# Kernel optimization log

Hardware: AMD Instinct MI355X
Metric: run time of the kernel (lower is better)

## Reference

```python
import math
import jax
import jax.numpy as jnp
from jax import lax

D_MODEL = 1024
BATCH = 8
SEQ = 4096
DEPTH = 4

GRID_W = 64
CTX_LEN = 256
N_EVEN = (DEPTH + 1) // 2
N_ODD = DEPTH // 2
EPS = 1e-6
NEG_INF = -1e30

MLA_HEADS = D_MODEL // 128
MLA_NOPE = 64
MLA_ROPE = 32
MLA_V = 64
MLA_QK = MLA_NOPE + MLA_ROPE
MLA_Q_RANK = 256
MLA_KV_RANK = 128
MLA_WIDTH = MLA_HEADS * MLA_V
MLA_SCALE = 1.0 / math.sqrt(MLA_QK)
ROPE_BASE = 10000.0
Q_BLOCK = 128

S5_CH = 16
S5_GROUPS = D_MODEL // 32
S5_WIDTH = S5_GROUPS * S5_CH
S5_STATE = 64
S5_DT_MIN = 0.001
S5_DT_MAX = 0.1

EV_S1 = MLA_Q_RANK
EV_S2 = EV_S1 + MLA_KV_RANK
EV_S3 = EV_S2 + MLA_ROPE
EV_S4 = EV_S3 + MLA_WIDTH
EV_S5 = EV_S4 + S5_WIDTH
EVEN_IN = EV_S5 + S5_WIDTH

NA_HEADS = D_MODEL // 64
NA_DH = 64
NA_WIDTH = NA_HEADS * NA_DH
NA_KH = 8
NA_KW = 16
NA_SCALE = 1.0 / math.sqrt(NA_DH)
ODD_IN = 4 * NA_WIDTH


def rmsnorm(x, g):
    xf = x.astype(jnp.float32)
    y = xf * lax.rsqrt(jnp.mean(xf * xf, axis=-1, keepdims=True) + EPS)
    return (y * g.astype(jnp.float32)).astype(x.dtype)


def softmax_f32(s):
    return jax.nn.softmax(s.astype(jnp.float32), axis=-1)


def axial_rope_tables(n_tok):
    t = jnp.arange(n_tok, dtype=jnp.int32)
    row = (t // GRID_W).astype(jnp.float32)
    col = (t % GRID_W).astype(jnp.float32)
    nf = MLA_ROPE // 4
    freqs = ROPE_BASE ** (-jnp.arange(nf, dtype=jnp.float32) / nf)
    ar = row[:, None] * freqs
    ac = col[:, None] * freqs
    cos = jnp.concatenate([jnp.cos(ar), jnp.cos(ar), jnp.cos(ac), jnp.cos(ac)], axis=-1)
    sin = jnp.concatenate([jnp.sin(ar), jnp.sin(ar), jnp.sin(ac), jnp.sin(ac)], axis=-1)
    return cos, sin


def apply_axial_rope(x, cos, sin):
    x4 = x.reshape(x.shape[:-1] + (2, 2, MLA_ROPE // 4))
    rot = jnp.stack([-x4[..., 1, :], x4[..., 0, :]], axis=-2).reshape(x.shape)
    return (x * cos + rot * sin).astype(x.dtype)


def mla_project(z, q_norm, kv_norm, w_uq, w_ukv):
    B, L, _ = z.shape
    q = (rmsnorm(z[..., :EV_S1], q_norm) @ w_uq).reshape(B, L, MLA_HEADS, MLA_QK)
    kv = (rmsnorm(z[..., EV_S1:EV_S2], kv_norm) @ w_ukv).reshape(B, L, MLA_HEADS, MLA_NOPE + MLA_V)
    k_rope = z[..., EV_S2:EV_S3]
    return q[..., :MLA_NOPE], q[..., MLA_NOPE:], kv[..., :MLA_NOPE], k_rope, kv[..., MLA_NOPE:]


def mla_scores(qn, qr, kn, kr):
    return (jnp.einsum('bqhd,bkhd->bhqk', qn, kn) + jnp.einsum('bqhr,bkr->bhqk', qr, kr)) * MLA_SCALE


def mla_latent_attention(qn, qr, kn_all, kr_all, v_all):
    B, L, H, _ = qn.shape
    nblk = L // Q_BLOCK
    qn_b = qn.reshape(B, nblk, Q_BLOCK, H, MLA_NOPE).transpose(1, 0, 2, 3, 4)
    qr_b = qr.reshape(B, nblk, Q_BLOCK, H, MLA_ROPE).transpose(1, 0, 2, 3, 4)

    def step(args):
        qn_i, qr_i = args
        p = softmax_f32(mla_scores(qn_i, qr_i, kn_all, kr_all)).astype(v_all.dtype)
        return jnp.einsum('bhqk,bkhd->bqhd', p, v_all)

    o = lax.map(step, (qn_b, qr_b))
    return o.transpose(1, 0, 2, 3, 4).reshape(B, L, MLA_WIDTH)


def s5_discretise(lam_re, lam_im, log_dt, b_re, b_im):
    dt = jnp.exp(log_dt)[:, None]
    lr = jnp.minimum(lam_re, -1e-4)
    li = lam_im
    mag = jnp.exp(lr * dt)
    lbr = mag * jnp.cos(li * dt)
    lbi = mag * jnp.sin(li * dt)
    den = lr * lr + li * li
    nr = lbr - 1.0
    k_re = (nr * lr + lbi * li) / den
    k_im = (lbi * lr - nr * li) / den
    bb_re = k_re[..., None] * b_re - k_im[..., None] * b_im
    bb_im = k_re[..., None] * b_im + k_im[..., None] * b_re
    return lbr, lbi, bb_re, bb_im


def _complex_affine_combine(e1, e2):
    a1r, a1i, b1r, b1i = e1
    a2r, a2i, b2r, b2i = e2
    return (a1r * a2r - a1i * a2i,
            a1r * a2i + a1i * a2r,
            a2r * b1r - a2i * b1i + b2r,
            a2r * b1i + a2i * b1r + b2i)


def s5_scan(u, lbr, lbi, bb_re, bb_im, h0):
    bu_re = jnp.einsum('blgh,gph->blgp', u, bb_re)
    bu_im = jnp.einsum('blgh,gph->blgp', u, bb_im)
    if h0 is not None:
        h0r, h0i = h0
        bu_re = bu_re.at[:, 0].add(lbr * h0r - lbi * h0i)
        bu_im = bu_im.at[:, 0].add(lbr * h0i + lbi * h0r)
    L = u.shape[1]
    a_re = jnp.broadcast_to(lbr[None, None], (1, L) + lbr.shape)
    a_im = jnp.broadcast_to(lbi[None, None], (1, L) + lbi.shape)
    _, _, x_re, x_im = lax.associative_scan(_complex_affine_combine, (a_re, a_im, bu_re, bu_im), axis=1)
    return x_re, x_im


def s5_readout(x_re, x_im, c_re, c_im):
    return jnp.einsum('blgp,ghp->blgh', x_re, c_re) - jnp.einsum('blgp,ghp->blgh', x_im, c_im)


def s5_bidirectional(u_lat, u_ctx, need_ctx, lam_re, lam_im, log_dt, b_re, b_im, c_re, c_im, d_skip):
    f32 = jnp.float32
    B, L, _ = u_lat.shape
    Lc = u_ctx.shape[1]
    ul = u_lat.astype(f32).reshape(B, L, S5_GROUPS, S5_CH)
    uc = u_ctx.astype(f32).reshape(B, Lc, S5_GROUPS, S5_CH)
    d = d_skip.astype(f32).reshape(S5_GROUPS, S5_CH)
    y_lat = ul * d
    y_ctx = uc * d
    for di in range(2):
        rev = di == 1
        lbr, lbi, bbr, bbi = s5_discretise(lam_re[di].astype(f32), lam_im[di].astype(f32),
                                           log_dt[di].astype(f32), b_re[di].astype(f32), b_im[di].astype(f32))
        ucd = jnp.flip(uc, axis=1) if rev else uc
        uld = jnp.flip(ul, axis=1) if rev else ul
        xc_re, xc_im = s5_scan(ucd, lbr, lbi, bbr, bbi, None)
        xl_re, xl_im = s5_scan(uld, lbr, lbi, bbr, bbi, (xc_re[:, -1], xc_im[:, -1]))
        cr = c_re[di].astype(f32)
        ci = c_im[di].astype(f32)
        yl = s5_readout(xl_re, xl_im, cr, ci)
        y_lat = y_lat + (jnp.flip(yl, axis=1) if rev else yl)
        if need_ctx:
            yc = s5_readout(xc_re, xc_im, cr, ci)
            y_ctx = y_ctx + (jnp.flip(yc, axis=1) if rev else yc)
    y_lat = y_lat.reshape(B, L, S5_WIDTH).astype(u_lat.dtype)
    y_ctx = y_ctx.reshape(B, Lc, S5_WIDTH).astype(u_ctx.dtype) if need_ctx else None
    return y_lat, y_ctx


def s5_glu(y, w_glu, b_glu):
    a = jax.nn.gelu(y) @ w_glu + b_glu
    return a[..., :S5_WIDTH] * jax.nn.sigmoid(a[..., S5_WIDTH:])


def even_mixer(h, hc, need_ctx, cos, sin, w_in, q_norm, kv_norm, w_uq, w_ukv,
               lam_re, lam_im, log_dt, b_re, b_im, c_re, c_im, d_skip, w_glu, b_glu, w_out):
    B, L, _ = h.shape
    Lc = hc.shape[1]
    z = h @ w_in
    zc = hc @ w_in
    qn, qr, kn, kr, v = mla_project(z, q_norm, kv_norm, w_uq, w_ukv)
    qn_c, qr_c, kn_c, kr_c, v_c = mla_project(zc, q_norm, kv_norm, w_uq, w_ukv)
    qr = apply_axial_rope(qr, cos[None, :, None, :], sin[None, :, None, :])
    kr = apply_axial_rope(kr, cos[None], sin[None])
    kn_all = jnp.concatenate([kn_c, kn], axis=1)
    kr_all = jnp.concatenate([kr_c, kr], axis=1)
    v_all = jnp.concatenate([v_c, v], axis=1)
    o_mla = mla_latent_attention(qn, qr, kn_all, kr_all, v_all)
    y_s5, y_s5_c = s5_bidirectional(z[..., EV_S4:EV_S5], zc[..., EV_S4:EV_S5], need_ctx,
                                    lam_re, lam_im, log_dt, b_re, b_im, c_re, c_im, d_skip)
    branch = jnp.concatenate([o_mla * jax.nn.silu(z[..., EV_S3:EV_S4]),
                              s5_glu(y_s5, w_glu, b_glu) * jax.nn.silu(z[..., EV_S5:])], axis=-1)
    out = branch @ w_out
    if not need_ctx:
        return out, None
    p_c = softmax_f32(mla_scores(qn_c, qr_c, kn_c, kr_c)).astype(v_c.dtype)
    o_c = jnp.einsum('bhqk,bkhd->bqhd', p_c, v_c).reshape(B, Lc, MLA_WIDTH)
    branch_c = jnp.concatenate([o_c * jax.nn.silu(zc[..., EV_S3:EV_S4]),
                                s5_glu(y_s5_c, w_glu, b_glu) * jax.nn.silu(zc[..., EV_S5:])], axis=-1)
    return out, branch_c @ w_out


def odd_mixer(h, hc, need_ctx, w_in, rpb, w_out):
    B, L, _ = h.shape
    Lc = hc.shape[1]
    rows = L // GRID_W
    kh = min(NA_KH, rows)
    nk = kh * GRID_W
    z = (h @ w_in).reshape(B, L, 4, NA_HEADS, NA_DH)
    q, k, v = z[:, :, 0], z[:, :, 1], z[:, :, 2]
    gate = z[:, :, 3].reshape(B, L, NA_WIDTH)
    zc = (hc @ w_in).reshape(B, Lc, 4, NA_HEADS, NA_DH)
    qc, kc, vc = zc[:, :, 0], zc[:, :, 1], zc[:, :, 2]
    gate_c = zc[:, :, 3].reshape(B, Lc, NA_WIDTH)

    qg = q.reshape(B, rows, GRID_W, NA_HEADS, NA_DH).transpose(1, 0, 2, 3, 4)
    kg = k.reshape(B, rows, GRID_W, NA_HEADS, NA_DH)
    vg = v.reshape(B, rows, GRID_W, NA_HEADS, NA_DH)
    col = jnp.arange(GRID_W, dtype=jnp.int32)
    cs = jnp.clip(col - NA_KW // 2, 0, GRID_W - NA_KW)
    col_mask = (col[None, :] >= cs[:, None]) & (col[None, :] < cs[:, None] + NA_KW)
    win_mask = jnp.tile(col_mask, (1, kh))
    dc_idx = jnp.clip(col[None, :] - col[:, None] + NA_KW - 1, 0, 2 * NA_KW - 2)

    def row_step(args):
        q_row, r = args
        rs = jnp.clip(r - kh // 2, 0, rows - kh)
        k_blk = lax.dynamic_slice_in_dim(kg, rs, kh, axis=1).reshape(B, nk, NA_HEADS, NA_DH)
        v_blk = lax.dynamic_slice_in_dim(vg, rs, kh, axis=1).reshape(B, nk, NA_HEADS, NA_DH)
        dr_idx = rs + jnp.arange(kh, dtype=jnp.int32) - r + NA_KH - 1
        bias = rpb[:, dr_idx][:, :, dc_idx]
        bias = bias.transpose(0, 2, 1, 3).reshape(NA_HEADS, GRID_W, nk)
        s_win = jnp.einsum('bqhd,bkhd->bhqk', q_row, k_blk) * NA_SCALE + bias
        s_win = jnp.where(win_mask, s_win.astype(jnp.float32), NEG_INF)
        s_ctx = (jnp.einsum('bqhd,bkhd->bhqk', q_row, kc) * NA_SCALE).astype(jnp.float32)
        p = softmax_f32(jnp.concatenate([s_win, s_ctx], axis=-1)).astype(v_blk.dtype)
        return (jnp.einsum('bhqk,bkhd->bqhd', p[..., :nk], v_blk)
                + jnp.einsum('bhqk,bkhd->bqhd', p[..., nk:], vc))

    o = lax.map(row_step, (qg, jnp.arange(rows, dtype=jnp.int32)))
# ... rest of the reference not shown
```

## Files before the change

### kernel.hip

```cpp
#include <hip/hip_runtime.h>
#include <hip/hip_cooperative_groups.h>
#include <cstdio>
#include <cstdint>
#include <cmath>
namespace cg = cooperative_groups;

#define LAS __attribute__((address_space(3)))
#define GASP __attribute__((address_space(1)))
template <class T> __device__ __forceinline__ T* gptr(const void* p) { return (T*)(GASP T*)(T*)p; }
typedef unsigned short bf16_t;
typedef short bf16x8 __attribute__((ext_vector_type(8)));
typedef float f32x4 __attribute__((ext_vector_type(4)));
typedef float f32x2 __attribute__((ext_vector_type(2)));
typedef unsigned u32x4 __attribute__((ext_vector_type(4)));
typedef unsigned u32x2 __attribute__((ext_vector_type(2)));

constexpr int DM = 1024, NB = 8, SEQ = 4096, CTXL = 256;
constexpr int MLAT = NB * SEQ, MCTX = NB * CTXL, MROWS = MLAT + MCTX;
constexpr int EVEN_IN = 1952, EVEN_INP = 2048;
constexpr int EV_S1 = 256, EV_S2 = 384, EV_S3 = 416, EV_S4 = 928, EV_S5 = 1440;
constexpr int NCH = 136, NCHP = 1280, NCHR = NB * NCH;
constexpr float EPS = 1e-6f;

constexpr size_t MiB = 1u << 20;
// ... 370 lines not shown
#undef PG8_MMA
#undef PG8_WAIT_V
#undef PG8_WAIT_L
#undef PG8_BAR
#undef PG8_SCHED
}
}

#define XB_TMO      128
#define XB_XCNT(j)  (256  + 64 * (j))
#define XB_XSUB(j)  (1280 + 64 * (j))
#define XB_XGEN(j)  (2304 + 64 * (j))
#define XB_TOP      3328
#define XB_TOPGEN   3392
#define XCD_BAR_WORDS 3456
#define XB_SPIN_CAP (1u << 22)
__device__ __forceinline__ unsigned xb_ld(unsigned* p)              { return __hip_atomic_load(p, __ATOMIC_RELAXED, __HIP_MEMORY_SCOPE_AGENT); }
__device__ __forceinline__ unsigned xb_add(unsigned* p, unsigned v) { return __hip_atomic_fetch_add(p, v, __ATOMIC_RELAXED, __HIP_MEMORY_SCOPE_AGENT); }
__device__ __forceinline__ unsigned xb_xcc_id() { return (unsigned)__builtin_amdgcn_s_getreg((3 << 11) | 20) & 0xFu; }
#define XB_SPIN(cond, bar) do { unsigned _sp = 0; while (cond) { __builtin_amdgcn_s_sleep(1); \
    if ((++_sp & 255u) == 0u) { if (xb_ld(&(bar)[XB_TMO])) break; if (_sp > XB_SPIN_CAP) { atomicAdd(&(bar)[XB_TMO], 1u); break; } } } } while (0)
struct XcdBarrier { unsigned* bar; unsigned x; volatile LAS unsigned* st; };
__device__ __forceinline__ XcdBarrier xcd_barrier_post(unsigned* bar, volatile LAS unsigned* st) {
    XcdBarrier b; b.bar = bar; b.x = xb_xcc_id(); b.st = st;
    if (threadIdx.x == 0) (void)xb_add(&bar[XB_XCNT(b.x)], 1u);
    return b;
}
__device__ __forceinline__ void xcd_barrier_complete(unsigned* bar, unsigned x, unsigned& nloc, unsigned& nx) {
    const unsigned G = gridDim.x * gridDim.y * gridDim.z;
    unsigned sum, cnt, mine, sp = 0u;
    for (;;) {
        sum = 0u; cnt = 0u; mine = 0u;
#pragma unroll
        for (unsigned j = 0; j < 16; ++j) { const unsigned c = xb_ld(&bar[XB_XCNT(j)]); sum += c; cnt += (c > 0u) ? 1u : 0u; mine = (j == x) ? c : mine; }
        if (sum == G) break;
        __builtin_amdgcn_s_sleep(1);
        if ((++sp & 255u) == 0u) { if (xb_ld(&bar[XB_TMO])) break; if (sp > XB_SPIN_CAP) { atomicAdd(&bar[XB_TMO], 1u); break; } }
    }
    nloc = mine > 0u ? mine : 1u; nx = cnt > 0u ? cnt : 1u;
}
__device__ __forceinline__ void xcd_barrier(const XcdBarrier& b) {
    asm volatile("s_waitcnt vmcnt(0)" ::: "memory");
    __syncthreads();
    if (threadIdx.x == 0) {
        unsigned* bar = b.bar;
        __builtin_amdgcn_s_waitcnt(0);
        unsigned nloc = b.st[0], nx = b.st[1];
        if (nloc == 0u) { xcd_barrier_complete(bar, b.x, nloc, nx); b.st[0] = nloc; b.st[1] = nx; }
        const unsigned old = xb_add(&bar[XB_XSUB(b.x)], 1u);
        const unsigned gen = old / nloc;
        if (old + 1u == (gen + 1u) * nloc) {
            __builtin_amdgcn_fence(__ATOMIC_RELEASE, "agent");
            asm volatile("s_waitcnt vmcnt(0)" ::: "memory");
            const unsigned og = xb_add(&bar[XB_TOP], 1u);
            const unsigned tg = og / nx;
            if (og + 1u == (tg + 1u) * nx) xb_add(&bar[XB_TOPGEN], 1u);
            else XB_SPIN(xb_ld(&bar[XB_TOPGEN]) == tg, bar);
            __builtin_amdgcn_fence(__ATOMIC_ACQUIRE, "agent");
            xb_add(&bar[XB_XGEN(b.x)], 1u);
            asm volatile("s_waitcnt vmcnt(0)" ::: "memory");
        } else {
            XB_SPIN(xb_ld(&bar[XB_XGEN(b.x)]) == gen, bar);
            __builtin_amdgcn_fence(__ATOMIC_ACQUIRE, "agent");
            asm volatile("s_waitcnt vmcnt(0)" ::: "memory");
        }
    }
    __syncthreads();
}

#ifndef PROBE_NOEPI
#define PROBE_NOEPI 0
#endif
#ifndef PROBE_SITES
#define PROBE_SITES 0
#endif
#ifndef PROBE_PRO
#define PROBE_PRO 1
#endif
#ifndef PROBE_WGT
#define PROBE_WGT 1
#endif
#ifndef PROBE_NAFAKE
#define PROBE_NAFAKE 0
#endif
#ifndef PROBE_MLAFAKE
#define PROBE_MLAFAKE 0
#endif
#ifndef PROBE_MLA
#define PROBE_MLA 1
#endif
#ifndef PROBE_NA
#define PROBE_NA 1
#endif
#ifndef PROBE_EW
#define PROBE_EW 1
#endif
#ifndef PROBE_S5
#define PROBE_S5 1
#endif
#ifndef PROBE_CARRY
#define PROBE_CARRY 1
#endif
constexpr int NWAVES = 8, NTHR = 512;
constexpr int LDS_BYTES = 147456;
struct Fr {
    LAS unsigned char* lds; int tid, lane, wave, gw, NGW, gt, NGT;
};
__device__ __forceinline__ Fr launder(Fr F) { asm volatile("" : "+v"(F.tid), "+v"(F.lane), "+v"(F.gt)); asm volatile("" : "+s"(F.wave), "+s"(F.gw)); return F; }

__device__ __forceinline__ void transpose_item(const float* W, int K, int N, bf16_t* WT, LAS float* scr, int item, int lane, int perm = 0, const float* kscale = nullptr) {
    const int nblk = N / 32, kb = item / nblk, nb = item % nblk, k0 = 64 * kb, n0 = 32 * nb;
#pragma unroll 8
    for (int i = 0; i < 32; ++i) { const int kk = 2 * i + (lane >> 5); float wv = W[(size_t)(k0 + kk) * N + n0 + (lane & 31)]; if (kscale) wv *= kscale[k0 + kk]; scr[kk * 33 + (lane & 31)] = wv; }
    asm volatile("s_waitcnt lgkmcnt(0)" ::: "memory");
    const int c = lane & 7;
#pragma unroll
    for (int j = 0; j < 4; ++j) { const int n = (lane >> 3) + 8 * j; const LAS float* s = scr + (8 * c) * 33 + n;
        u32x4 o; o.x = pk2(s[0 * 33], s[1 * 33]); o.y = pk2(s[2 * 33], s[3 * 33]); o.z = pk2(s[4 * 33], s[5 * 33]); o.w = pk2(s[6 * 33], s[7 * 33]);
        int nr = n0 + n; if (perm == 1) { const int cp = nr & 511; nr = 256 * (cp >> 7) + ((nr >> 9) << 7) + (cp & 127); }
        *(u32x4*)(WT + (size_t)nr * K + k0 + 8 * c) = o; }
    asm volatile("s_waitcnt lgkmcnt(0)" ::: "memory");
}

__device__ __forceinline__ void phase_mod(KArgs a0, const Fr& F0) {
    const Fr F = launder(F0); const KArgs a = klaunder(a0);
    LAS float* sc = (LAS float*)F.lds;
    LAS float* red = sc + 9 * 1024;
    float* MOD = (float*)(WSP(a) + WS_MOD);
    const float* c = INP(a, 1); const float* cc = INP(a, 3); const float* ada_w = INP(a, 4); const float* ada_b = INP(a, 5);
    if ((int)blockIdx.x < 192) {
        for (int i = F.tid; i < 9 * 1024; i += NTHR) { const int r = i >> 10, k = i & 1023; const float v = (r < 8) ? c[r * 1024 + k] : cc[k]; sc[i] = silu_f(v); }
    }
    __syncthreads();
    for (int item = blockIdx.x; item < 192; item += gridDim.x) {
        const int l = item / 48, cch = item % 48, col = cch * 64 + F.lane;
        const float* W = ada_w + (size_t)l * 1024 * 3072 + col;
        float acc[9];
#pragma unroll
        for (int r = 0; r < 9; ++r) acc[r] = 0.f;
        const int k0 = F.wave * 128;
#pragma unroll 16
        for (int k = k0; k < k0 + 128; ++k) { const float w = W[(size_t)k * 3072];
#pragma unroll
            for (int r = 0; r < 9; ++r) acc[r] += sc[r * 1024 + k] * w; }
#pragma unroll
        for (int r = 0; r < 9; ++r) red[(F.wave * 9 + r) * 64 + F.lane] = acc[r];
        __syncthreads();
        for (int i = F.tid; i < 576; i += NTHR) { const int r = i >> 6, ln = i & 63; float s = 0.f;
#pragma unroll
            for (int w = 0; w < 8; ++w) s += red[(w * 9 + r) * 64 + ln];
            MOD[(size_t)(l * 9 + r) * 3072 + cch * 64 + ln] = s + ada_b[l * 3072 + cch * 64 + ln]; }
        __syncthreads();
    }
}

__device__ __forceinline__ void phase_weights(KArgs a0, const Fr& F0, int l) {
    const Fr F = launder(F0); const KArgs a = klaunder(a0);
    LAS float* scr = (LAS float*)(F.lds + F.wave * 16384);
    const int i = l >> 1;
    if ((l & 1) == 0) {
        const float* w_in = INP(a, 8) + (size_t)i * 1024 * EVEN_IN; const float* w_uq = INP(a, 11) + (size_t)i * 256 * 768; const float* w_ukv = INP(a, 12) + (size_t)i * 128 * 1024;
        const float* w_glu = INP(a, 21) + (size_t)i * 512 * 1024; const float* w_out = INP(a, 23) + (size_t)i * 1024 * 1024;
        constexpr int I0 = 16 * 61, I1 = 4 * 24, I2 = 2 * 32, I3 = 8 * 32, I4 = 16 * 32, NI = I0 + I1 + I2 + I3 + I4;
        for (int it = F.gw; it < NI; it += F.NGW) {
            int r = it;
            if (r < I0) { transpose_item(w_in, 1024, EVEN_IN, (bf16_t*)(WSP(a) + WS_WEVIN), scr, r, F.lane); continue; } r -= I0;
// ... 302 lines not shown
  const int kst0 = KSWZ(kr0, kc0 * 16), kst1 = KSWZ(kr1, kc1 * 16);
  const int vb0 = (int)(uintptr_t)V_lds + v_rd_base(lane);
  struct { bf16x8 vs, ks0, ks1; } sr_[2];
#define ROWB(k0) (((k0) < 256) ? (MLAT + b * 256 + (k0)) : (b * 4096 + (k0) - 256))
#define SLOAD(i, k0) do { if (FAKE == 1) break; const size_t rb_ = (size_t)ROWB(k0); sr_[i].vs = *reinterpret_cast<const bf16x8*>(vsrc + rb_ * 1024); \
    sr_[i].ks0 = *reinterpret_cast<const bf16x8*>(ksrc0 + rb_ * kstr0); sr_[i].ks1 = *reinterpret_cast<const bf16x8*>(ksrc1 + rb_ * kstr1); } while (0)
#define SWRITE(bf, i) do { *(bf16x8*)(V_lds + (bf) * SHM_V + vst) = sr_[i].vs; *(bf16x8*)(K_lds + (bf) * SHM_K + kst0) = sr_[i].ks0; \
    *(bf16x8*)(K_lds + (bf) * SHM_K + kst1) = sr_[i].ks1; } while (0)
#define RESC(a) do { if (__any((a) < 1.f)) { if (hi == 0) al_l[r32] = (a); asm volatile("s_waitcnt lgkmcnt(0)" ::: "memory"); \
    _Pragma("unroll") for (int d = 0; d < 2; ++d) _Pragma("unroll") for (int r = 0; r < 16; ++r) o[d][r] *= al_l[crow(r, hi)]; } } while (0)
#define BARX() do { if (FAKE != 3) __syncthreads(); } while (0)
#define QKT(P0, P1, KS) do { if (FAKE == 5) { P0 = f32x16{}; P1 = f32x16{}; } else qkt(P0, P1, KS, qr, r32, hi, m_reg); } while (0)
#define PSM(P0, P1, MN, AL) do { if (FAKE == 2) { AL = 1.f; } else partialSM<false>(P0, P1, m_reg, AL); } while (0)
#define PSM0(P0, P1, AL) do { if (FAKE == 2) { AL = 1.f; } else partialSM<true>(P0, P1, m_reg, AL); } while (0)
#define FSM(P0, P1, AL) do { if (FAKE == 2) { u32x4 w_ = {__float_as_uint(P0[0]), __float_as_uint(P0[1]), __float_as_uint(P1[0]), __float_as_uint(P1[1])}; pa0 = pa1 = pa2 = pa3 = *reinterpret_cast<bf16x8*>(&w_); } else finishSM(P0, P1, AL, l_reg, pa0, pa1, pa2, pa3); } while (0)
#define PVD(VB) do { if (FAKE != 4) pv_d0(o, VB, pa0, pa1, pa2, pa3); } while (0)
  f32x16 pA0, pA1, pB0, pB1; float mnA, mnB, alA, alB; bf16x8 pa0, pa1, pa2, pa3; const int NT = nkeys / KVBLK;
  int bo_prev = 0, bo_cur = 0, bo_next = SHM_V;
#define ROT3() do { bo_prev = bo_cur; bo_cur = bo_next; bo_next = (bo_next == 2 * SHM_V) ? 0 : bo_next + SHM_V; } while (0)
#define SWRITE3(off, i) do { if (FAKE == 1) break; *(bf16x8*)(V_lds + (off) + vst) = sr_[i].vs; *(bf16x8*)(K_lds + (off) + kst0) = sr_[i].ks0; *(bf16x8*)(K_lds + (off) + kst1) = sr_[i].ks1; } while (0)
  SLOAD(0, 0); SLOAD(1, KVBLK); SWRITE3(0, 0); SLOAD(0, 2 * KVBLK);
  BARX();
  SWRITE3(bo_next, 1); SLOAD(1, 3 * KVBLK);
  QKT(pA0, pA1, K_lds + bo_cur); PSM0(pA0, pA1, alA); RESC(alA);
  ROT3();
  for (int j = 1; j + 1 < NT; j += 2) {
    BARX();
    SWRITE3(bo_next, 0); { const int tn = (j + 3 < NT) ? j + 3 : NT - 1; SLOAD(0, tn * KVBLK); }
    QKT(pB0, pB1, K_lds + bo_cur);
    FSM(pA0, pA1, alA);
    PVD(vb0 + bo_prev); PSM(pB0, pB1, mnB, alB); RESC(alB);
    ROT3();
    BARX();
    SWRITE3(bo_next, 1); { const int tn = (j + 4 < NT) ? j + 4 : NT - 1; SLOAD(1, tn * KVBLK); }
    QKT(pA0, pA1, K_lds + bo_cur);
    FSM(pB0, pB1, alB);
    PVD(vb0 + bo_prev); PSM(pA0, pA1, mnA, alA); RESC(alA);
    ROT3();
  }
  BARX();
  QKT(pB0, pB1, K_lds + bo_cur);
  FSM(pA0, pA1, alA);
  PVD(vb0 + bo_prev); PSM(pB0, pB1, mnB, alB); RESC(alB);
  FSM(pB0, pB1, alB);
  PVD(vb0 + bo_cur);
#undef ROT3
#undef BARX
#undef QKT
#undef PSM
#undef PSM0
#undef FSM
#undef PVD
#undef SWRITE3
  if (hi == 0) li_l[r32] = l_reg; asm volatile("s_waitcnt lgkmcnt(0)" ::: "memory");
  float rli[16];
#pragma unroll
  for (int r = 0; r < 16; ++r) rli[r] = __builtin_amdgcn_rcpf(li_l[crow(r, hi)]);
  { LAS float* stg = (LAS float*)(unsigned)(uintptr_t)(lds + 3 * SHM_V + 3 * SHM_K + 2048) + wid * (32 * 36);
#pragma unroll
    for (int d0 = 0; d0 < 2; ++d0) {
      u32x4 gw[2];
#pragma unroll
      for (int i2 = 0; i2 < 2; ++i2) { const size_t qrow = (size_t)(qrow0 + wid * QBLK + 16 * i2 + (lane >> 2)); gw[i2] = *(const u32x4*)(Z + qrow * 1024 + h * 64 + d0 * 32 + 8 * (lane & 3)); }
#pragma unroll
      for (int r = 0; r < 16; ++r) stg[crow(r, hi) * 36 + r32] = o[d0][r] * rli[r];
      asm volatile("s_waitcnt lgkmcnt(0)" ::: "memory");
#pragma unroll
      for (int i2 = 0; i2 < 2; ++i2) { const size_t qrow = (size_t)(qrow0 + wid * QBLK + 16 * i2 + (lane >> 2));
        const LAS f32x4* sp = (const LAS f32x4*)(stg + (16 * i2 + (lane >> 2)) * 36 + 8 * (lane & 3)); const f32x4 a0 = sp[0], a1 = sp[1]; const u32x4 g = gw[i2];
        u32x4 w; w.x = pk2(a0[0] * silu_f(lo16(g.x)), a0[1] * silu_f(hi16(g.x))); w.y = pk2(a0[2] * silu_f(lo16(g.y)), a0[3] * silu_f(hi16(g.y)));
        w.z = pk2(a1[0] * silu_f(lo16(g.z)), a1[1] * silu_f(hi16(g.z))); w.w = pk2(a1[2] * silu_f(lo16(g.w)), a1[3] * silu_f(hi16(g.w)));
        *(u32x4*)(BR + qrow * 1024 + h * 64 + d0 * 32 + 8 * (lane & 3)) = w; }
      asm volatile("s_waitcnt lgkmcnt(0)" ::: "memory");
    } }
#undef ROWB
#undef SLOAD
#undef SWRITE
#undef RESC
}
#undef KSWZ
#undef SBAR
}

template <int FAKE> __device__ __forceinline__ void phase_mla(KArgs a0, const Fr& F0) {
    const Fr F = launder(F0); const KArgs a = klaunder(a0);
    const bf16_t* Q0 = (const bf16_t*)(WSP(a) + WS_Q0); const bf16_t* KV0 = (const bf16_t*)(WSP(a) + WS_KV0); const bf16_t* KR = (const bf16_t*)(WSP(a) + WS_KR);
    const bf16_t* Z = (const bf16_t*)(WSP(a) + WS_GATE); bf16_t* BR = (bf16_t*)(WSP(a) + WS_HB);
    const int vcu = (gridDim.x % 8 == 0) ? ((int)blockIdx.x % 8) * ((int)gridDim.x / 8) + (int)blockIdx.x / 8 : (int)blockIdx.x;
    for (int u = vcu; u < 1024 + 64; u += gridDim.x) {
        __syncthreads();
        if (u < 1024) { const int bh = u >> 4, qb = u & 15, b = bh >> 3, h = bh & 7; mla::unit<FAKE>(Q0, KV0, KR, Z, BR, b * 4096 + qb * 256, b, h, 4352, (char*)F.lds); }
        else { const int bh = u - 1024, b = bh >> 3, h = bh & 7; mla::unit<FAKE>(Q0, KV0, KR, Z, BR, MLAT + b * 256, b, h, 256, (char*)F.lds); }
    }
    __syncthreads();
}

namespace na {
using f32x16 = __attribute__((ext_vector_type(16))) float;
constexpr float C1 = 0.125f * 1.4426950408889634f, L2E = 1.4426950408889634f, THR2 = 11.5f;
__device__ __forceinline__ int crow(int r, int hi) { return (r & 3) + 8 * (r >> 2) + 4 * hi; }
__device__ __forceinline__ unsigned cvtpk(float lo, float hi) { unsigned r; asm volatile("v_cvt_pk_bf16_f32 %0, %1, %2" : "=v"(r) : "v"(lo), "v"(hi)); return r; }
constexpr int RING_OFF = 0, SLOT = 16384, NSLOT = 4, TAB_OFF = 69632, WSF_OFF = 73728, STG_OFF = 81920;
template <int FAKE> __device__ __forceinline__ void item(bf16_t* __restrict__ Z, const bf16_t* __restrict__ VT, LAS unsigned char* lds, int b, int h, bool lat, int q4) {
  int tid_ = threadIdx.x; asm volatile("" : "+v"(tid_));
  const int tid = tid_, lane = tid & 63, r32 = lane & 31, hi = lane >> 5, wid = __builtin_amdgcn_readfirstlane(tid >> 6);
  const LAS float* tab = (const LAS float*)(lds + TAB_OFF); LAS float* wsf = (LAS float*)(lds + WSF_OFF) + wid * 64;
  const int rp = 2 * q4 + (wid >> 2), ct = wid & 3;
  int rq = 0, cq = 0, qtok;
  if (lat) { rq = 2 * rp + (r32 >> 4); cq = 16 * ct + (r32 & 15); qtok = b * 4096 + rq * 64 + cq; } else qtok = MLAT + b * 256 + 32 * wid + r32;
  int rs0 = 2 * rp - 4; rs0 = rs0 < 0 ? 0 : (rs0 > 56 ? 56 : rs0);
  int rs1 = 2 * rp - 3; rs1 = rs1 < 0 ? 0 : (rs1 > 56 ? 56 : rs1);
  int u0 = 16 * ct - 8; u0 = u0 < 0 ? 0 : (u0 > 32 ? 32 : u0);
  int rsq = rq - 4; rsq = rsq < 0 ? 0 : (rsq > 56 ? 56 : rsq);
  int csq = cq - 8; csq = csq < 0 ? 0 : (csq > 48 ? 48 : csq);
  int rsA = 4 * q4 - 4; rsA = rsA < 0 ? 0 : (rsA > 56 ? 56 : rsA);
  int rsB = 4 * q4 - 1; rsB = rsB < 0 ? 0 : (rsB > 56 ? 56 : rsB);
  const int nst = lat ? 4 + (rsB - rsA + 8) : 4;
  bf16x8 qr[4];
  { const bf16_t* qp = Z + (size_t)qtok * 4096 + h * 64 + hi * 8;
#pragma unroll
    for (int d0 = 0; d0 < 4; ++d0) qr[d0] = *reinterpret_cast<const bf16x8*>(qp + d0 * 16); }
  const int srow = 8 * wid + (lane >> 3), sch = (lane & 7) ^ ((srow >> 1) & 7);
  const bf16_t* ksrc = Z + (size_t)srow * 4096 + 1024 + h * 64 + 8 * sch;
  const bf16_t* vsrc = VT + ((size_t)sch * 1024 + h * 64 + srow) * 8;
#define TOKB(s) (((s) < 4) ? (MLAT + b * 256 + 64 * (s)) : (b * 4096 + (rsA + (s) - 4) * 64))
  const unsigned ldsb = (unsigned)(uintptr_t)(lds + RING_OFF) + (unsigned)wid * 1024u;
#define GLDS16(gsrc, dst) do { unsigned keep_; asm volatile("s_mov_b32 %0, m0\n\ts_mov_b32 m0, %2\n\ts_nop 0\n\tglobal_load_lds_dwordx4 %1, off\n\ts_mov_b32 m0, %0" : "=&s"(keep_) : "v"(gsrc), "s"(dst) : "memory"); } while (0)
#define ISSUE(s) do { if (FAKE == 1) break; const int tb_ = TOKB(s); const unsigned sl_ = (unsigned)__builtin_amdgcn_readfirstlane(ldsb + (unsigned)(((s) & 3) * SLOT)); \
    GLDS16(ksrc + (size_t)tb_ * 4096, sl_); GLDS16(vsrc + (size_t)(tb_ >> 3) * 8192, sl_ + 8192u); } while (0)
  const int swz = (r32 >> 1) & 7;
  f32x16 o[2] = {}; float m_reg = 0.f, l_reg = 0.f;
#define PK4(P, BASE, OUT) do { unsigned a0 = cvtpk(P[BASE + 0], P[BASE + 1]), a1 = cvtpk(P[BASE + 2], P[BASE + 3]);   \
    unsigned b0 = cvtpk(P[BASE + 4], P[BASE + 5]), b1 = cvtpk(P[BASE + 6], P[BASE + 7]);                              \
    auto r0 = __builtin_amdgcn_permlane32_swap(a0, b0, false, false); auto r1 = __builtin_amdgcn_permlane32_swap(a1, b1, false, false); \
    u32x4 w = {r0[0], r1[0], r0[1], r1[1]}; OUT = *reinterpret_cast<bf16x8*>(&w); } while (0)
#define BLOCK(SL, krow0, kswz, vch0, WIN, kr, FIRSTB) do { \
    bf16x8 kf[4], vf[2][2]; \
    { const LAS unsigned char* kp_ = (SL) + ((krow0) + r32) * 128; \
      _Pragma("unroll") for (int d0 = 0; d0 < 4; ++d0) kf[d0] = *(const LAS bf16x8*)(kp_ + (((2 * d0 + hi) ^ (kswz)) << 4)); \
      _Pragma("unroll") for (int d0 = 0; d0 < 2; ++d0) _Pragma("unroll") for (int ks = 0; ks < 2; ++ks) \
        vf[d0][ks] = *(const LAS bf16x8*)((SL) + 8192 + (32 * d0 + r32) * 128 + ((((vch0) + 2 * ks + hi) ^ swz) << 4)); } \
    f32x16 p; \
    _Pragma("unroll") for (int r = 0; r < 16; ++r) p[r] = -m_reg;                   \
    if (FAKE != 5) { _Pragma("unroll") for (int d0 = 0; d0 < 4; ++d0) p = __builtin_amdgcn_mfma_f32_32x32x16_bf16(kf[d0], qr[d0], p, 0, 0, 0); } \
    if (FAKE != 2) { \
    if (WIN) { \
      const bool rowok = (unsigned)((kr) - rsq) < 8u; \
      const LAS float* tp = tab + ((kr) - rq + 7) * 31 + (u0 - cq + 15) + 4 * hi; \
      const int kc0 = u0 + 4 * hi - csq; \
      _Pragma("unroll") for (int r = 0; r < 16; ++r) { const int off = (r & 3) + 8 * (r >> 2); const bool ok = rowok && ((unsigned)(kc0 + off) < 16u); \
        const float bv = tp[off]; p[r] = ok ? (p[r] + bv) : -1e30f; } \
    } \
    float bmax = p[0]; \
    _Pragma("unroll") for (int r = 1; r < 16; ++r) bmax = fmaxf(bmax, p[r]); \
    { auto rr = __builtin_amdgcn_permlane32_swap(__float_as_uint(bmax), __float_as_uint(bmax), false, false); bmax = fmaxf(__uint_as_float(rr[0]), __uint_as_float(rr[1])); } \
    if ((FIRSTB) || !__all(bmax <= THR2)) { \
      const float dl = (FIRSTB) ? bmax : fmaxf(bmax, 0.f); m_reg += dl; \
      _Pragma("unroll") for (int r = 0; r < 16; ++r) p[r] -= dl; \
      if (!(FIRSTB)) { const float alpha = __builtin_amdgcn_exp2f(-dl); l_reg *= alpha; \
        if (hi == 0) wsf[r32] = alpha; asm volatile("s_waitcnt lgkmcnt(0)" ::: "memory"); \
        _Pragma("unroll") for (int d = 0; d < 2; ++d) _Pragma("unroll") for (int r = 0; r < 16; ++r) o[d][r] *= wsf[crow(r, hi)]; } \
    } \
    float ps = 0.f; \
    _Pragma("unroll") for (int r = 0; r < 16; ++r) { p[r] = __builtin_amdgcn_exp2f(p[r]); ps += p[r]; } \
    l_reg += ps; \
    } \
    bf16x8 pa0, pa1; PK4(p, 0, pa0); PK4(p, 8, pa1); \
    if (FAKE != 4) { _Pragma("unroll") for (int d0 = 0; d0 < 2; ++d0) { o[d0] = __builtin_amdgcn_mfma_f32_32x32x16_bf16(pa0, vf[d0][0], o[d0], 0, 0, 0); o[d0] = __builtin_amdgcn_mfma_f32_32x32x16_bf16(pa1, vf[d0][1], o[d0], 0, 0, 0); } } \
  } while (0)
  const int kswzw = ((u0 + r32) >> 1) & 7;
  ISSUE(0); ISSUE(1);
  for (int s = 0; s < nst; ++s) {
    if (s + 1 < nst) asm volatile("s_waitcnt vmcnt(2)" ::: "memory"); else asm volatile("s_waitcnt vmcnt(0)" ::: "memory");
    asm volatile("s_waitcnt lgkmcnt(0)" ::: "memory");
    if (FAKE != 3) __builtin_amdgcn_s_barrier();
// ... 165 lines not shown
```

Before: 3.901 ms.

## Add software-pipelined MLA attention unit with direct-to-LDS DMA and interleaved softmax

Adds a new MLA attention unit that streams K and V tiles into a three-slot LDS ring with global_load_lds DMA. Each step interleaves the QK^T MFMAs of the next tile with the exp/pack and PV MFMAs of the previous tile under explicit sched barriers. It uses a lazy max-threshold rescale, so the running max is only updated when scores exceed a threshold. The goal is to hide memory latency and softmax VALU work behind matrix-core work in the dominant attention phase. The cost is much more complex scheduling, heavy register pressure and the numerical assumptions of lazy rescaling.

```diff
diff --git a/kernel.hip b/kernel.hip
--- a/kernel.hip
+++ b/kernel.hip
@@ -476,6 +476,9 @@
 #endif
 #ifndef PROBE_NAFAKE
 #define PROBE_NAFAKE 0
+#endif
+#ifndef MLA_V2
+#define MLA_V2 1
 #endif
 #ifndef PROBE_MLAFAKE
 #define PROBE_MLAFAKE 0
@@ -944,6 +947,205 @@
 #undef SBAR
 }
 
+namespace mla2 {
+using s16x4 = __attribute__((ext_vector_type(4))) short;
+using f32x16 = __attribute__((ext_vector_type(16))) float;
+typedef short v4i16_t __attribute__((ext_vector_type(4)));
+typedef __attribute__((address_space(3))) const char* lds_cptr;
+typedef float f32x2_t __attribute__((ext_vector_type(2))); typedef __bf16 bf16x2_t __attribute__((ext_vector_type(2)));
+constexpr int NSLOT = 3, KSLOT = 12288, VSLOT = 8192;
+constexpr int LDS_K = 0, LDS_V = NSLOT * KSLOT, LDS_WS = LDS_V + NSLOT * VSLOT, LDS_STG = LDS_WS + 2048, LDS_END = LDS_STG + 8 * 4608;
+#define SBAR() __builtin_amdgcn_sched_barrier(0)
+__device__ __forceinline__ int crow(int r, int hi) { return (r & 3) + 8 * (r >> 2) + 4 * hi; }
+__device__ __forceinline__ void glds16(const void* gsrc, unsigned lds_dst) { unsigned keep;
+  asm volatile("s_mov_b32 %0, m0\n\ts_mov_b32 m0, %2\n\ts_nop 0\n\tglobal_load_lds_dwordx4 %1, off\n\ts_mov_b32 m0, %0" : "=&s"(keep) : "v"(gsrc), "s"(lds_dst) : "memory"); }
+__device__ __forceinline__ float max3f(float a, float b, float c) { float r; asm("v_max3_f32 %0, %1, %2, %3" : "=v"(r) : "v"(a), "v"(b), "v"(c)); return r; }
+__device__ __forceinline__ float max2f(float a, float b) { float r; asm("v_max_f32_e32 %0, %1, %2" : "=v"(r) : "v"(a), "v"(b)); return r; }
+__device__ __forceinline__ float fadd_s(float a, float b) { float r; asm("v_add_f32_e32 %0, %1, %2" : "=v"(r) : "v"(a), "v"(b)); return r; }
+__device__ __forceinline__ float fsub_s(float a, float b) { float r; asm("v_sub_f32_e32 %0, %1, %2" : "=v"(r) : "v"(a), "v"(b)); return r; }
+__device__ __forceinline__ unsigned cvtpk_s(float lo, float hi) { f32x2_t v = {lo, hi}; bf16x2_t b = __builtin_convertvector(v, bf16x2_t); return __builtin_bit_cast(unsigned, b); }
+#define WAIT_BAR(N) asm volatile("s_waitcnt vmcnt(" #N ") lgkmcnt(0)\n\ts_barrier" ::: "memory")
+__device__ __forceinline__ void qkt6(f32x16& p0, f32x16& p1, lds_cptr Kslot, const bf16x8* qr, const f32x16& negm, int r32, int hi) {
+  lds_cptr kb = Kslot + hi * 1024 + r32 * 16;
+#pragma unroll
+  for (int d0 = 0; d0 < 6; ++d0) {
+    const bf16x8 b0 = *(const LAS bf16x8*)(kb + d0 * 2048), b1 = *(const LAS bf16x8*)(kb + d0 * 2048 + 512);
+    if (d0 == 0) { p0 = __builtin_amdgcn_mfma_f32_32x32x16_bf16(b0, qr[0], negm, 0, 0, 0); p1 = __builtin_amdgcn_mfma_f32_32x32x16_bf16(b1, qr[0], negm, 0, 0, 0); }
+    else { p0 = __builtin_amdgcn_mfma_f32_32x32x16_bf16(b0, qr[d0], p0, 0, 0, 0); p1 = __builtin_amdgcn_mfma_f32_32x32x16_bf16(b1, qr[d0], p1, 0, 0, 0); } }
+}
+__device__ __forceinline__ void kload2(bf16x8* kf, lds_cptr kp, int j) { kf[2 * j] = *(const LAS bf16x8*)(kp + j * 2048); kf[2 * j + 1] = *(const LAS bf16x8*)(kp + j * 2048 + 512); }
+__device__ __forceinline__ s16x4 vtr(lds_cptr p) { return __builtin_bit_cast(s16x4, __builtin_amdgcn_ds_read_tr16_b64_v4i16((__attribute__((address_space(3))) v4i16_t*)p)); }
+__device__ __forceinline__ float rowmax(const f32x16& p0, const f32x16& p1) {
+  float a = max3f(p0[0], p0[1], p1[0]), b = max3f(p0[2], p0[3], p1[1]); a = max3f(a, p1[2], p1[3]);
+#pragma unroll
+  for (int r = 4; r < 16; r += 4) { a = max3f(a, p0[r], p0[r + 1]); b = max3f(b, p0[r + 2], p0[r + 3]); a = max3f(a, p1[r], p1[r + 1]); b = max3f(b, p1[r + 2], p1[r + 3]); }
+  const float m = max2f(a, b);
+  auto rr = __builtin_amdgcn_permlane32_swap(__float_as_uint(m), __float_as_uint(m), false, false);
+  return max2f(__uint_as_float(rr[0]), __uint_as_float(rr[1]));
+}
+template <int THRL> __device__ __forceinline__ void unit(const bf16_t* __restrict__ Q0, const bf16_t* __restrict__ KV0, const bf16_t* __restrict__ KR, const bf16_t* __restrict__ GATE, bf16_t* __restrict__ BR,
+                                                         int qrow0, int b, int h, int nkeys, LAS unsigned char* lds) {
+  int tid_ = threadIdx.x; asm volatile("" : "+v"(tid_));
+  const int tid = tid_, lane = tid & 63, r32 = lane & 31, hi = lane >> 5; const int wid = __builtin_amdgcn_readfirstlane(tid >> 6);
+  const unsigned lds0 = (unsigned)(uintptr_t)lds;
+  LAS float* wsf = (LAS float*)(lds + LDS_WS) + wid * 64;
+  const bf16_t* ks0 = KV0 + (size_t)lane * 1024 + h * 128 + wid * 8;
+  const bf16_t* ks1 = KR + (size_t)lane * 32 + (wid & 3) * 8;
+  const bf16_t* vs = KV0 + (size_t)(16 * (wid & 3) + (lane >> 2)) * 1024 + h * 128 + 64 + (wid >> 2) * 32 + (lane & 3) * 8;
+  const unsigned kd0 = lds0 + LDS_K + wid * 1024, kd1 = lds0 + LDS_K + (8 + (wid & 3)) * 1024, vd = lds0 + LDS_V + wid * 1024;
+#define ROWB(t) (((t) < 4) ? (MLAT + b * 256 + 64 * (t)) : (b * 4096 + 64 * ((t) - 4)))
+#define DMA_K(t, slot) do { const size_t rb_ = (size_t)ROWB(t); glds16(ks0 + rb_ * 1024, (unsigned)__builtin_amdgcn_readfirstlane(kd0 + (slot))); glds16(ks1 + rb_ * 32, (unsigned)__builtin_amdgcn_readfirstlane(kd1 + (slot))); } while (0)
+#define DMA_V(t, slot) do { const size_t rb_ = (size_t)ROWB(t); glds16(vs + rb_ * 1024, (unsigned)__builtin_amdgcn_readfirstlane(vd + (slot))); } while (0)
+  const lds_cptr shm3 = (lds_cptr)lds; const lds_cptr kp0 = shm3 + LDS_K + hi * 1024 + r32 * 16;
+  const lds_cptr vp0 = shm3 + LDS_V + ((lane >> 4) & 1) * 32 + (lane & 3) * 8 + (4 * hi + ((lane & 15) >> 2)) * 64;
+  bf16x8 kf[12];
+  const int NT = nkeys / 64;
+  DMA_K(0, 0); DMA_V(0, 0); DMA_K(1, KSLOT);
+  bf16x8 qr[6];
+  { const bf16_t* Qw = Q0 + (size_t)(qrow0 + wid * 32 + r32) * 768 + h * 96 + hi * 8;
+#pragma unroll
+    for (int d0 = 0; d0 < 6; ++d0) qr[d0] = *reinterpret_cast<const bf16x8*>(Qw + d0 * 16); }
+  float mhat = 0.f, l_reg = 0.f; f32x16 o[2]; o[0] = f32x16{}; o[1] = f32x16{}; f32x16 negm = f32x16{}; asm volatile("" : "+v"(negm));
+  bool resc = false;
+#define START(P0, P1) do { const float rm = rowmax(P0, P1); resc = false; \
+    { const float dl = rm; mhat = fadd_s(mhat, dl); \
+      _Pragma("unroll") for (int r = 0; r < 16; ++r) { P0[r] = fsub_s(P0[r], dl); P1[r] = fsub_s(P1[r], dl); } \
+      _Pragma("unroll") for (int r = 0; r < 16; ++r) negm[r] = -mhat; asm volatile("" : "+v"(negm)); } \
+    _Pragma("unroll") for (int r = 0; r < 16; ++r) P0[r] = __builtin_amdgcn_exp2f(P0[r]); } while (0)
+#define RESC() do { if (resc) { asm volatile("s_waitcnt lgkmcnt(0)" ::: "memory"); \
+      _Pragma("unroll") for (int d_ = 0; d_ < 2; ++d_) _Pragma("unroll") for (int r = 0; r < 16; ++r) o[d_][r] *= wsf[crow(r, hi)]; } } while (0)
+  f32x16 pA0, pA1, pB0, pB1;
+  int ks_cur = 0, ks_next = KSLOT, vs_prev = 0, vs_cur = 0, vs_next = VSLOT;
+#define ROT() do { ks_cur = ks_next; ks_next = (ks_next == (NSLOT - 1) * KSLOT) ? 0 : ks_next + KSLOT; vs_prev = vs_cur; vs_cur = vs_next; vs_next = (vs_next == (NSLOT - 1) * VSLOT) ? 0 : vs_next + VSLOT; } while (0)
+  DMA_K(2, 2 * KSLOT);
+  WAIT_BAR(5);
+  qkt6(pA0, pA1, shm3 + LDS_K, qr, negm, r32, hi); asm volatile("s_nop 15\n\ts_nop 7" : "+v"(pA0), "+v"(pA1));
+  START(pA0, pA1);
+#pragma unroll
+  for (int r = 0; r < 16; ++r) pA1[r] = __builtin_amdgcn_exp2f(pA1[r]);
+  WAIT_BAR(0);
+  DMA_K(3, 0); DMA_V(1, VSLOT);
+  ROT();
+#pragma unroll
+  for (int j = 0; j < 6; ++j) kload2(kf, kp0 + ks_cur, j);
+  WAIT_BAR(3);
+  s16x4 vlo[8], vhi[8]; u32x4 pw0, pw1, pw2, pw3;
+#define PKW(P, B) cvtpk_s(P[B], P[B + 1])
+#define PAF(k) __builtin_bit_cast(bf16x8, pw##k)
+#define VFR(i) (bf16x8){vlo[i][0], vlo[i][1], vlo[i][2], vlo[i][3], vhi[i][0], vhi[i][1], vhi[i][2], vhi[i][3]}
+#define PIN(x) asm volatile("" : "+v"(x))
+#define MX3(a, b, c) __builtin_fmaxf(__builtin_fmaxf((a), (b)), (c))
+#define GAPA(MF, A0, A1, A2, A3, W0, W1, PW) do { MF; sacc += A0; sacc += A1; sacc += A2; sacc += A3; PIN(sacc); W0; W1; PIN(PW); SBAR(); } while (0)
+#define GAPM(MF) do { MF; SBAR(); } while (0)
+#define EX(v) __builtin_amdgcn_exp2f(v)
+#define GAPB(MF, X, B) do { MF; X[B] = EX(X[B]); X[B + 1] = EX(X[B + 1]); X[B + 2] = EX(X[B + 2]); X[B + 3] = EX(X[B + 3]); PIN(X); SBAR(); } while (0)
+#define VRD(i) do { vlo[i] = vtr(vp_ + (((i) >> 2) * 4096 + ((i) & 3) * 1024)); vhi[i] = vtr(vp_ + (((i) >> 2) * 4096 + ((i) & 3) * 1024 + 512)); } while (0)
+#define KRD(G, j) do { if (G) { kload2(kf, kp0 + ks_next, j); SBAR(); } } while (0)
+#define MF32(A, B, C) __builtin_amdgcn_mfma_f32_32x32x16_bf16(A, B, C, 0, 0, 0)
+#define STEP(C0, C1, P0, P1, t, GK, GV, GL) do { SBAR(); \
+    const lds_cptr vp_ = vp0 + vs_prev; \
+    VRD(0); SBAR(); float sacc = (P0[0] + P0[1]); \
+    GAPA(C0 = MF32(kf[0], qr[0], negm), P0[2], P0[3], P0[4], P0[5],     pw0[0] = PKW(P0, 0), pw0[1] = PKW(P0, 2), pw0); \
+    VRD(4); SBAR(); GAPA(C1 = MF32(kf[1], qr[0], negm), P0[6], P0[7], P0[8], P0[9],     pw0[2] = PKW(P0, 4), pw0[3] = PKW(P0, 6), pw0); \
+    VRD(1); SBAR(); GAPA(C0 = MF32(kf[2], qr[1], C0),   P0[10], P0[11], P0[12], P0[13], pw1[0] = PKW(P0, 8), pw1[1] = PKW(P0, 10), pw1); \
+    VRD(5); SBAR(); GAPA(C1 = MF32(kf[3], qr[1], C1),   P0[14], P0[15], P1[0], P1[1],   pw1[2] = PKW(P0, 12), pw1[3] = PKW(P0, 14), pw1); \
+    VRD(2); SBAR(); GAPA(C0 = MF32(kf[4], qr[2], C0),   P1[2], P1[3], P1[4], P1[5],     pw2[0] = PKW(P1, 0), pw2[1] = PKW(P1, 2), pw2); \
+    VRD(6); SBAR(); GAPA(C1 = MF32(kf[5], qr[2], C1),   P1[6], P1[7], P1[8], P1[9],     pw2[2] = PKW(P1, 4), pw2[3] = PKW(P1, 6), pw2); \
+    VRD(3); SBAR(); GAPA(C0 = MF32(kf[6], qr[3], C0),   P1[10], P1[11], P1[12], P1[13], pw3[0] = PKW(P1, 8), pw3[1] = PKW(P1, 10), pw3); \
+    VRD(7); SBAR(); GAPA(C1 = MF32(kf[7], qr[3], C1),   P1[14], P1[15], 0.f, 0.f,       pw3[2] = PKW(P1, 12), pw3[3] = PKW(P1, 14), pw3); \
+    GAPM(C0 = MF32(kf[8], qr[4], C0)); GAPM(C1 = MF32(kf[9], qr[4], C1)); GAPM(C0 = MF32(kf[10], qr[5], C0)); GAPM(C1 = MF32(kf[11], qr[5], C1)); \
+    l_reg += sacc; \
+    if (GK) { DMA_K((t) + 3, ks_cur); } if (GV) { DMA_V((t) + 1, vs_next); } \
+    { float a = MX3(C0[0], C0[1], C1[0]), bq = MX3(C0[2], C0[3], C1[1]); a = MX3(a, C1[2], C1[3]); \
+      _Pragma("unroll") for (int r = 4; r < 16; r += 4) { a = MX3(a, C0[r], C0[r + 1]); bq = MX3(bq, C0[r + 2], C0[r + 3]); a = MX3(a, C1[r], C1[r + 1]); bq = MX3(bq, C1[r + 2], C1[r + 3]); } \
+      float rm = __builtin_fmaxf(a, bq); { auto rr = __builtin_amdgcn_permlane32_swap(__float_as_uint(rm), __float_as_uint(rm), false, false); rm = __builtin_fmaxf(__uint_as_float(rr[0]), __uint_as_float(rr[1])); } \
+      resc = false; \
+      if (__builtin_expect(__any(rm > (float)THRL), 0)) { const float dl = __builtin_fmaxf(rm, 0.f); mhat += dl; \
+        _Pragma("unroll") for (int r = 0; r < 16; ++r) { C0[r] -= dl; C1[r] -= dl; } \
+        _Pragma("unroll") for (int r = 0; r < 16; ++r) negm[r] = -mhat; asm volatile("" : "+v"(negm)); \
+        const float f = __builtin_amdgcn_exp2f(-dl); l_reg *= f; if (hi == 0) wsf[r32] = f; resc = true; } } \
+    SBAR(); \
+    KRD(GL, 0); GAPB(o[0] = MF32(PAF(0), VFR(0), o[0]), C0, 0); \
+    KRD(GL, 1); GAPB(o[1] = MF32(PAF(0), VFR(4), o[1]), C0, 4); \
+    KRD(GL, 2); GAPB(o[0] = MF32(PAF(1), VFR(1), o[0]), C0, 8); \
+    KRD(GL, 3); GAPB(o[1] = MF32(PAF(1), VFR(5), o[1]), C0, 12); \
+    KRD(GL, 4); GAPB(o[0] = MF32(PAF(2), VFR(2), o[0]), C1, 0); \
+    KRD(GL, 5); GAPB(o[1] = MF32(PAF(2), VFR(6), o[1]), C1, 4); \
+    GAPB(o[0] = MF32(PAF(3), VFR(3), o[0]), C1, 8); \
+    GAPB(o[1] = MF32(PAF(3), VFR(7), o[1]), C1, 12); \
+  } while (0)
+  int t = 1;
+  for (; t + 5 < NT; t += 2) {
+    STEP(pB0, pB1, pA0, pA1, t, true, true, true);     WAIT_BAR(3); RESC(); ROT();
+    STEP(pA0, pA1, pB0, pB1, t + 1, true, true, true); WAIT_BAR(3); RESC(); ROT();
+  }
+#define ENDW(tt) do { if ((tt) + 3 < NT) { WAIT_BAR(3); } else if ((tt) + 2 < NT) { WAIT_BAR(1); } else { WAIT_BAR(0); } } while (0)
+  for (; t + 1 < NT; t += 2) {
+    STEP(pB0, pB1, pA0, pA1, t, (t + 3 < NT), (t + 1 < NT), (t + 1 < NT));     ENDW(t);     RESC(); ROT();
+    STEP(pA0, pA1, pB0, pB1, t + 1, (t + 4 < NT), (t + 2 < NT), (t + 2 < NT)); ENDW(t + 1); RESC(); ROT();
+  }
+  STEP(pB0, pB1, pA0, pA1, NT - 1, false, false, false); RESC();
+  { float sacc = pB0[0] + pB0[1];
+#pragma unroll
+    for (int r = 2; r < 16; ++r) sacc += pB0[r];
+#pragma unroll
+    for (int r = 0; r < 16; ++r) sacc += pB1[r];
+    l_reg += sacc;
+    pw0 = (u32x4){PKW(pB0, 0), PKW(pB0, 2), PKW(pB0, 4), PKW(pB0, 6)}; pw1 = (u32x4){PKW(pB0, 8), PKW(pB0, 10), PKW(pB0, 12), PKW(pB0, 14)};
+    pw2 = (u32x4){PKW(pB1, 0), PKW(pB1, 2), PKW(pB1, 4), PKW(pB1, 6)}; pw3 = (u32x4){PKW(pB1, 8), PKW(pB1, 10), PKW(pB1, 12), PKW(pB1, 14)};
+    SBAR();
+    const lds_cptr vp_ = vp0 + vs_cur;
+    VRD(0); VRD(1); VRD(2); VRD(3); VRD(4); VRD(5); VRD(6); VRD(7);
+    o[0] = MF32(PAF(0), VFR(0), o[0]); o[1] = MF32(PAF(0), VFR(4), o[1]); o[0] = MF32(PAF(1), VFR(1), o[0]); o[1] = MF32(PAF(1), VFR(5), o[1]);
+    o[0] = MF32(PAF(2), VFR(2), o[0]); o[1] = MF32(PAF(2), VFR(6), o[1]); o[0] = MF32(PAF(3), VFR(3), o[0]); o[1] = MF32(PAF(3), VFR(7), o[1]); }
+  { auto rr = __builtin_amdgcn_permlane32_swap(__float_as_uint(l_reg), __float_as_uint(l_reg), false, false); l_reg = __uint_as_float(rr[0]) + __uint_as_float(rr[1]); }
+  if (hi == 0) wsf[32 + r32] = l_reg; asm volatile("s_waitcnt lgkmcnt(0)" ::: "memory");
+  float rli[16];
+#pragma unroll
+  for (int r = 0; r < 16; ++r) rli[r] = __builtin_amdgcn_rcpf(wsf[32 + crow(r, hi)]);
+  { LAS float* stg = (LAS float*)(lds + LDS_STG) + wid * (32 * 36);
+#pragma unroll
+    for (int d0 = 0; d0 < 2; ++d0) {
+      u32x4 gw[2];
+#pragma unroll
+      for (int i2 = 0; i2 < 2; ++i2) { const size_t qrow = (size_t)(qrow0 + wid * 32 + 16 * i2 + (lane >> 2)); gw[i2] = *(const u32x4*)(GATE + qrow * 1024 + h * 64 + d0 * 32 + 8 * (lane & 3)); }
+#pragma unroll
+      for (int r = 0; r < 16; ++r) stg[crow(r, hi) * 36 + r32] = o[d0][r] * rli[r];
+      asm volatile("s_waitcnt lgkmcnt(0)" ::: "memory");
+#pragma unroll
+      for (int i2 = 0; i2 < 2; ++i2) { const size_t qrow = (size_t)(qrow0 + wid * 32 + 16 * i2 + (lane >> 2));
+        const LAS f32x4* sp = (const LAS f32x4*)(stg + (16 * i2 + (lane >> 2)) * 36 + 8 * (lane & 3)); const f32x4 a0 = sp[0], a1 = sp[1]; const u32x4 g = gw[i2];
+        u32x4 w; w.x = pk2(a0[0] * silu_f(lo16(g.x)), a0[1] * silu_f(hi16(g.x))); w.y = pk2(a0[2] * silu_f(lo16(g.y)), a0[3] * silu_f(hi16(g.y)));
+        w.z = pk2(a1[0] * silu_f(lo16(g.z)), a1[1] * silu_f(hi16(g.z))); w.w = pk2(a1[2] * silu_f(lo16(g.w)), a1[3] * silu_f(hi16(g.w)));
+        *(u32x4*)(BR + qrow * 1024 + h * 64 + d0 * 32 + 8 * (lane & 3)) = w; }
+      asm volatile("s_waitcnt lgkmcnt(0)" ::: "memory");
+    } }
+  asm volatile("s_waitcnt vmcnt(0) lgkmcnt(0)\n\ts_barrier" ::: "memory");
+#undef ROWB
+#undef DMA_K
+#undef DMA_V
+#undef START
+#undef RESC
+#undef ROT
+#undef PKW
+#undef PAF
+#undef VFR
+#undef PIN
+#undef MX3
+#undef GAPA
+#undef GAPM
+#undef EX
+#undef GAPB
+#undef VRD
+#undef KRD
+#undef MF32
+#undef STEP
+#undef ENDW
+}
+#undef SBAR
+#undef WAIT_BAR
+}
+
 template <int FAKE> __device__ __forceinline__ void phase_mla(KArgs a0, const Fr& F0) {
     const Fr F = launder(F0); const KArgs a = klaunder(a0);
     const bf16_t* Q0 = (const bf16_t*)(WSP(a) + WS_Q0); const bf16_t* KV0 = (const bf16_t*)(WSP(a) + WS_KV0); const bf16_t* KR = (const bf16_t*)(WSP(a) + WS_KR);
@@ -951,8 +1153,8 @@
     const int vcu = (gridDim.x % 8 == 0) ? ((int)blockIdx.x % 8) * ((int)gridDim.x / 8) + (int)blockIdx.x / 8 : (int)blockIdx.x;
     for (int u = vcu; u < 1024 + 64; u += gridDim.x) {
         __syncthreads();
-        if (u < 1024) { const int bh = u >> 4, qb = u & 15, b = bh >> 3, h = bh & 7; mla::unit<FAKE>(Q0, KV0, KR, Z, BR, b * 4096 + qb * 256, b, h, 4352, (char*)F.lds); }
-        else { const int bh = u - 1024, b = bh >> 3, h = bh & 7; mla::unit<FAKE>(Q0, KV0, KR, Z, BR, MLAT + b * 256, b, h, 256, (char*)F.lds); }
+        if (u < 1024) { const int bh = u >> 4, qb = u & 15, b = bh >> 3, h = bh & 7; if (MLA_V2 && FAKE == 0) mla2::unit<11>(Q0, KV0, KR, Z, BR, b * 4096 + qb * 256, b, h, 4352, F.lds); else mla::unit<FAKE>(Q0, KV0, KR, Z, BR, b * 4096 + qb * 256, b, h, 4352, (char*)F.lds); }
+        else { const int bh = u - 1024, b = bh >> 3, h = bh & 7; if (MLA_V2 && FAKE == 0) mla2::unit<11>(Q0, KV0, KR, Z, BR, MLAT + b * 256, b, h, 256, F.lds); else mla::unit<FAKE>(Q0, KV0, KR, Z, BR, MLAT + b * 256, b, h, 256, (char*)F.lds); }
     }
     __syncthreads();
 }
```

Result: faster. 3.751 ms (-3.9%).
